# Kernel optimization log

Hardware: AMD Instinct MI355X
Metric: run time of the kernel (lower is better)

## Reference

```python
import math
import jax, jax.numpy as jnp
from jax import lax
import numpy as np

D_MODEL = 2048
BATCH = 2
SEQ = 4096
DEPTH = 2

GRID_W = 64
CTX_LEN = 256
HEAD_DIM = 128
N_HEADS_NA = 6
N_HEADS_MLA = 5
N_HEADS_DIFF = 5
NA_KH = 8
NA_KW = 16
MLA_Q_RANK = 768
MLA_KV_RANK = 512
MLA_NOPE_DIM = 128
MLA_ROPE_DIM = 64
MLA_V_DIM = 128
DIFF_QK_DIM = HEAD_DIM // 2
FFN_DIM = 5632
N_MOD = 9
ROPE_THETA = 10000.0
NORM_EPS = 1e-6
Q_BLOCK = 128
NEG_INF = -1e30
NA_W = N_HEADS_NA * HEAD_DIM
MLA_W = N_HEADS_MLA * MLA_V_DIM
DIFF_W = N_HEADS_DIFF * HEAD_DIM
MIX_W = NA_W + MLA_W + DIFF_W
IN_SPLITS = (NA_W, NA_W, NA_W, MLA_Q_RANK, MLA_KV_RANK, MLA_ROPE_DIM, DIFF_W, DIFF_W, DIFF_W, D_MODEL, D_MODEL, D_MODEL)
IN_W = sum(IN_SPLITS)
NA_SCALE = HEAD_DIM ** -0.5
MLA_SCALE = (MLA_NOPE_DIM + MLA_ROPE_DIM) ** -0.5
DIFF_SCALE = DIFF_QK_DIM ** -0.5


def rmsnorm(x, g):
    xf = x.astype(jnp.float32)
    y = xf * lax.rsqrt(jnp.mean(xf * xf, axis=-1, keepdims=True) + NORM_EPS)
    return (y * g.astype(jnp.float32)).astype(x.dtype)


def modulate(x, g, shift, scale):
    return rmsnorm(x, g) * (1 + scale) + shift


def swiglu(h, w_in, w_out):
    a, b = jnp.split(h @ w_in, 2, axis=-1)
    return (jax.nn.silu(a) * b) @ w_out


def split_cols(p, sizes):
    return jnp.split(p, [int(i) for i in np.cumsum(sizes)[:-1]], axis=-1)


def to_heads(t, n_heads):
    return t.reshape(*t.shape[:2], n_heads, -1)


def rope_2d(x, rows, cols):
    half = x.shape[-1] // 2
    quarter = half // 2
    freqs = ROPE_THETA ** (-jnp.arange(quarter, dtype=jnp.float32) / quarter)

    def rotate(xp, pos):
        ang = pos.astype(jnp.float32)[:, None] * freqs
        cos = jnp.cos(ang)[:, None, :].astype(xp.dtype)
        sin = jnp.sin(ang)[:, None, :].astype(xp.dtype)
        x1, x2 = xp[..., :quarter], xp[..., quarter:]
        return jnp.concatenate([x1 * cos - x2 * sin, x1 * sin + x2 * cos], axis=-1)

    return jnp.concatenate([rotate(x[..., :half], rows), rotate(x[..., half:], cols)], axis=-1)


def scores(q, k, scale):
    return jnp.einsum('bqhd,bkhd->bhqk', q, k).astype(jnp.float32) * scale


def attend(q, k, v, scale):
    p = jax.nn.softmax(scores(q, k, scale), axis=-1).astype(v.dtype)
    return jnp.einsum('bhqk,bkhd->bqhd', p, v)


def diff_attend(q1, q2, k1, k2, v, lam, subln, lambda_init):
    p1 = jax.nn.softmax(scores(q1, k1, DIFF_SCALE), axis=-1)
    p2 = jax.nn.softmax(scores(q2, k2, DIFF_SCALE), axis=-1)
    o = jnp.einsum('bhqk,bkhd->bqhd', (p1 - lam * p2).astype(v.dtype), v)
    return rmsnorm(o, subln) * (1.0 - lambda_init)


def sweep_query_blocks(fn, *qs):
    B, S = qs[0].shape[:2]
    nb = S // Q_BLOCK
    blocks = tuple(jnp.moveaxis(q.reshape(B, nb, Q_BLOCK, *q.shape[2:]), 1, 0) for q in qs)
    out = lax.map(lambda xs: fn(*xs), blocks)
    out = jnp.moveaxis(out, 0, 1)
    return out.reshape(B, S, *out.shape[3:])


def neighbourhood_attention(q, k, v, k_ctx, v_ctx, rpb):
    B, S, H, Dh = q.shape
    rows_n = S // GRID_W
    kh = min(NA_KH, rows_n)
    kw = NA_KW
    r = jnp.arange(rows_n)
    col = jnp.arange(GRID_W)
    r0 = jnp.clip(r - kh // 2, 0, rows_n - kh)
    row_idx = r0[:, None] + jnp.arange(kh)[None, :]
    c0 = jnp.clip(col - kw // 2, 0, GRID_W - kw)
    col_ok = (col[None, :] >= c0[:, None]) & (col[None, :] < c0[:, None] + kw)
    grid = lambda t: t.reshape(B, rows_n, GRID_W, H, Dh)
    qg = grid(q)
    kg = jnp.take(grid(k), row_idx.reshape(-1), axis=1).reshape(B, rows_n, kh, GRID_W, H, Dh)
    vg = jnp.take(grid(v), row_idx.reshape(-1), axis=1).reshape(B, rows_n, kh, GRID_W, H, Dh)
    s_loc = jnp.einsum('brqhd,brjkhd->bhrqjk', qg, kg).astype(jnp.float32) * NA_SCALE
    row_off = row_idx - r[:, None] + (NA_KH - 1)
    col_off = jnp.clip(col[None, :] - col[:, None], -(NA_KW - 1), NA_KW - 1) + (NA_KW - 1)
    bias = rpb[:, row_off[:, None, :, None], col_off[None, :, None, :]]
    s_loc = jnp.where(col_ok[:, None, :], s_loc + bias.astype(jnp.float32), NEG_INF)
    n_loc = kh * GRID_W
    s_loc = s_loc.reshape(B, H, rows_n, GRID_W, n_loc)
    s_ctx = jnp.einsum('brqhd,bkhd->bhrqk', qg, k_ctx).astype(jnp.float32) * NA_SCALE
    p = jax.nn.softmax(jnp.concatenate([s_loc, s_ctx], axis=-1), axis=-1).astype(v.dtype)
    p_loc = p[..., :n_loc].reshape(B, H, rows_n, GRID_W, kh, GRID_W)
    o = (jnp.einsum('bhrqjk,brjkhd->brqhd', p_loc, vg)
         + jnp.einsum('bhrqk,bkhd->brqhd', p[..., n_loc:], v_ctx))
    return o.reshape(B, S, H * Dh)


def token_mixer(h, hc, w_in, na_rpb, mla_q_norm, mla_kv_norm, mla_w_uq, mla_w_ukv,
                diff_lambda, diff_subln, w_branch, w_out, lambda_init, rows, cols, with_ctx_out):
    p = split_cols(h @ w_in, IN_SPLITS)
    pc = split_cols(hc @ w_in, IN_SPLITS)

    na_q, na_k, na_v = (to_heads(t, N_HEADS_NA) for t in p[0:3])
    na_qc, na_kc, na_vc = (to_heads(t, N_HEADS_NA) for t in pc[0:3])
    o_na = neighbourhood_attention(na_q, na_k, na_v, na_kc, na_vc, na_rpb)

    def mla_queries(cq):
        return to_heads(rmsnorm(cq, mla_q_norm) @ mla_w_uq, N_HEADS_MLA)

    def mla_keys_values(ckv, k_pe):
        kv = to_heads(rmsnorm(ckv, mla_kv_norm) @ mla_w_ukv, N_HEADS_MLA)
        k_nope, v = kv[..., :MLA_NOPE_DIM], kv[..., MLA_NOPE_DIM:]
        k_pe = jnp.broadcast_to(k_pe, k_nope.shape[:-1] + (MLA_ROPE_DIM,))
        return jnp.concatenate([k_nope, k_pe], axis=-1), v

    mq = mla_queries(p[3])
    mq = jnp.concatenate([mq[..., :MLA_NOPE_DIM], rope_2d(mq[..., MLA_NOPE_DIM:], rows, cols)], axis=-1)
    mk, mv = mla_keys_values(p[4], rope_2d(p[5][:, :, None, :], rows, cols))
    mkc, mvc = mla_keys_values(pc[4], pc[5][:, :, None, :])
    mk_all = jnp.concatenate([mkc, mk], axis=1)
    mv_all = jnp.concatenate([mvc, mv], axis=1)
    o_mla = sweep_query_blocks(lambda qb: attend(qb, mk_all, mv_all, MLA_SCALE), mq)

    lam = (jnp.exp(jnp.sum(diff_lambda[0] * diff_lambda[1]))
           - jnp.exp(jnp.sum(diff_lambda[2] * diff_lambda[3])) + lambda_init)
    dq, dk, dv = (to_heads(t, N_HEADS_DIFF) for t in p[6:9])
    dqc, dkc, dvc = (to_heads(t, N_HEADS_DIFF) for t in pc[6:9])
    halves = lambda t: (t[..., :DIFF_QK_DIM], t[..., DIFF_QK_DIM:])
    rot = lambda t: rope_2d(t, rows, cols)
    dq1, dq2 = (rot(t) for t in halves(dq))
    dk1, dk2 = (rot(t) for t in halves(dk))
    dk1c, dk2c = halves(dkc)
    dk1_all = jnp.concatenate([dk1c, dk1], axis=1)
    dk2_all = jnp.concatenate([dk2c, dk2], axis=1)
    dv_all = jnp.concatenate([dvc, dv], axis=1)
    o_diff = sweep_query_blocks(
        lambda q1b, q2b: diff_attend(q1b, q2b, dk1_all, dk2_all, dv_all, lam, diff_subln, lambda_init),
        dq1, dq2)

    def merge(a, b, d, g_a, g_b, g_d):
        flat = lambda t: t.reshape(*t.shape[:2], -1)
        y = (jax.nn.sigmoid(g_a) * (flat(a) @ w_branch[:NA_W])
             + jax.nn.sigmoid(g_b) * (flat(b) @ w_branch[NA_W:NA_W + MLA_W])
             + jax.nn.sigmoid(g_d) * (flat(d) @ w_branch[NA_W + MLA_W:]))
        return y @ w_out

    out = merge(o_na, o_mla, o_diff, p[9], p[10], p[11])
    if not with_ctx_out:
        return out, None
    dq1c, dq2c = halves(dqc)
    oc = merge(attend(na_qc, na_kc, na_vc, NA_SCALE),
               attend(mla_queries(pc[3]), mkc, mvc, MLA_SCALE),
               diff_attend(dq1c, dq2c, dk1c, dk2c, dvc, lam, diff_subln, lambda_init),
               pc[9], pc[10], pc[11])
    return out, oc


def setup_inputs(seed: int = 0) -> dict:
    key = jax.random.key(seed)
    ks = jax.random.split(key, 20)
    nrm = lambda k, shape: jax.random.normal(k, shape, jnp.float32)
    w = lambda k, shape, fan_in, gain=1.0: nrm(k, shape) * (gain * fan_in ** -0.5)
    gn = lambda k, shape: 1.0 + 0.1 * nrm(k, shape)
    return {
        "x": nrm(ks[0], (BATCH, SEQ, D_MODEL)),
        "c": nrm(ks[1], (BATCH, D_MODEL)),
        "ctx": nrm(ks[2], (BATCH, CTX_LEN, D_MODEL)),
        "c_ctx": nrm(ks[3], (D_MODEL,)),
        "w_ada": w(ks[4], (DEPTH, D_MODEL, N_MOD * D_MODEL), D_MODEL, 0.5),
        "b_ada": 0.02 * nrm(ks[5], (DEPTH, N_MOD * D_MODEL)),
        "norm_w": gn(ks[6], (DEPTH, 3, D_MODEL)),
        "ffn_w_in": w(ks[7], (DEPTH, 2, D_MODEL, 2 * FFN_DIM), D_MODEL),
        "ffn_w_out": w(ks[8], (DEPTH, 2, FFN_DIM, D_MODEL), FFN_DIM),
        "w_in": w(ks[9], (DEPTH, D_MODEL, IN_W), D_MODEL),
        "na_rpb": 0.1 * nrm(ks[10], (DEPTH, N_HEADS_NA, 2 * NA_KH - 1, 2 * NA_KW - 1)),
        "mla_q_norm": gn(ks[11], (DEPTH, MLA_Q_RANK)),
        "mla_kv_norm": gn(ks[12], (DEPTH, MLA_KV_RANK)),
        "mla_w_uq": w(ks[13], (DEPTH, MLA_Q_RANK, N_HEADS_MLA * (MLA_NOPE_DIM + MLA_ROPE_DIM)), MLA_Q_RANK),
        "mla_w_ukv": w(ks[14], (DEPTH, MLA_KV_RANK, N_HEADS_MLA * (MLA_NOPE_DIM + MLA_V_DIM)), MLA_KV_RANK),
        "diff_lambda": 0.1 * nrm(ks[15], (DEPTH, 4, DIFF_QK_DIM)),
        "diff_subln": gn(ks[16], (DEPTH, HEAD_DIM)),
        "w_branch": w(ks[17], (DEPTH, MIX_W, D_MODEL), MIX_W),
        "w_out": w(ks[18], (DEPTH, D_MODEL, D_MODEL), D_MODEL),
        "final_norm": gn(ks[19], (D_MODEL,)),
    }
# ... rest of the reference not shown
```

## Files before the change

kernel.hip:

```cpp
#include <hip/hip_runtime.h>
#include <cstdio>
#include <cstdint>

#define GAS __attribute__((address_space(1)))
#define LAS __attribute__((address_space(3)))
typedef unsigned short bf16_t;
typedef short bf16x8 __attribute__((ext_vector_type(8)));
typedef float f32x4 __attribute__((ext_vector_type(4)));
typedef float f32x2 __attribute__((ext_vector_type(2)));
typedef unsigned u32x4 __attribute__((ext_vector_type(4)));
typedef unsigned u32x2 __attribute__((ext_vector_type(2)));

constexpr int D = 2048, NBATCH = 2, SEQ = 4096, DEPTH = 2, CTXL = 256, FF = 5632, NMOD = 9, GRIDW = 64;
constexpr int ML = NBATCH * SEQ;
constexpr int MC = NBATCH * CTXL;
constexpr int M = ML + MC;
constexpr int INW = 11712, MODLD = NMOD * D;
constexpr int NA_W = 768, MLA_W = 640, DF_W = 640, QRANK = 768, KVRANK = 512;
constexpr int H_NA = 6, H_MLA = 5, H_DF = 5;
constexpr float NORM_EPS = 1e-6f, LOG2E = 1.4426950408889634f;
constexpr float NA_SCALE = 0.08838834764831845f, MLA_SCALE = 0.07216878364870322f, DF_SCALE = 0.125f;
constexpr int NWAVES = 8, NTHREADS = 512;
constexpr int LDH = D + 64;
constexpr int LDX = D + 32;

constexpr size_t al256(size_t x) { return (x + 255) & ~(size_t)255; }
constexpr size_t WS_CTL = 0, CTL_ZERO_BYTES = 1u << 20;
constexpr int CW_TMO = 0, CW_AQ = 1024, CW_BAR = 4096, CW_WCV = 8192;
constexpr size_t WS_MOD = 65536;
constexpr size_t WS_SSQ = 524288;
constexpr int NFUSE = 3 * DEPTH;
constexpr size_t WS_SSQX = WS_SSQ + (size_t)DEPTH * 2 * M * 4;
constexpr size_t WS_PCNT = WS_SSQX + (size_t)NFUSE * ML * 4;
static_assert(WS_MOD + (size_t)DEPTH * 3 * MODLD * 4 <= WS_SSQ && WS_SSQX % 256 == 0 && WS_PCNT % 256 == 0 && WS_PCNT + (size_t)NFUSE * 32 * 256 <= CTL_ZERO_BYTES, "ctl map");
constexpr size_t WS_ROPE = CTL_ZERO_BYTES;
constexpr size_t WS_XS   = WS_ROPE + 8192;
constexpr size_t WS_H    = WS_XS   + al256((size_t)M * LDX * 4);
constexpr size_t WS_U    = WS_H    + al256((size_t)M * LDH * 2);
constexpr size_t WS_NAQ  = WS_U    + al256((size_t)M * FF * 2);
constexpr size_t WS_NAK  = WS_NAQ  + al256((size_t)M * 768 * 2);
constexpr size_t WS_CQ   = WS_NAK  + al256((size_t)M * 768 * 2);
constexpr size_t WS_CKV  = WS_CQ   + al256((size_t)M * 768 * 2);
constexpr size_t WS_DQ   = WS_CKV  + al256((size_t)M * 512 * 2);
constexpr size_t WS_DK   = WS_DQ   + al256((size_t)M * 640 * 2);
constexpr size_t WS_G    = WS_DK   + al256((size_t)M * 640 * 2);
constexpr size_t WS_VTIN = WS_G    + al256((size_t)M * 6144 * 2);
constexpr size_t WS_MQ   = WS_VTIN + al256((size_t)1536 * M * 2);
constexpr size_t WS_MK   = WS_MQ   + al256((size_t)M * 1024 * 2);
constexpr size_t WS_VTM  = WS_MK   + al256((size_t)M * 960 * 2);
constexpr size_t WS_OMIX = WS_VTM  + al256((size_t)768 * M * 2);
constexpr size_t WS_YF   = WS_OMIX + al256((size_t)M * D * 2);
constexpr size_t WS_Y    = WS_YF   + al256((size_t)M * LDX * 4);
constexpr size_t WS_WFI  = WS_Y    + al256((size_t)M * D * 2);
constexpr size_t WFI_SZ = (size_t)2 * FF * D * 2, WFO_SZ = (size_t)D * FF * 2, WIN_ROWS = 10496, WIN_SZ = WIN_ROWS * D * 2, WVT_SZ = (size_t)1536 * D * 2;
constexpr size_t WUQ_SZ = (size_t)1024 * 768 * 2, WUK_SZ = (size_t)768 * 512 * 2, WSQ_SZ = (size_t)D * D * 2;
constexpr size_t WS_WFO  = WS_WFI + 4 * WFI_SZ;
constexpr size_t WS_WIN  = WS_WFO + 4 * WFO_SZ;
constexpr size_t WS_WVT  = WS_WIN + 2 * WIN_SZ;
constexpr size_t WS_WUQ  = WS_WVT + 2 * WVT_SZ;
constexpr size_t WS_WUK  = WS_WUQ + 2 * WUQ_SZ;
constexpr size_t WS_WUV  = WS_WUK + 2 * WUK_SZ;
// ... 670 lines not shown
    for (int k = 0; k < 8; ++k) {
        const int x = (x0 + k) & 7, lo = x * NLC, n = (lo + NLC <= NI) ? NLC : (NI - lo);
        if (!((live >> x) & 1ull)) continue;
        for (;;) {
            unsigned b = 0u;
            if (lane == 0) b = __hip_atomic_fetch_add(ctr + 64 * x, (unsigned)WCV_TAKE, RLX_AGENT);
            b = (unsigned)__builtin_amdgcn_readfirstlane((int)b);
            if ((int)b >= n) break;
            const int cnt = (n - (int)b < WCV_TAKE) ? n - (int)b : WCV_TAKE, j0 = jlo + lo + (int)b;
            f32x4 va[8], vb[8], vc[8];
            if (cnt == WCV_TAKE) {
                CvItem ca = convert_decode(args, L, half, j0), cb = convert_decode(args, L, half, j0 + 1), cc = ca;
                cv_load(ca, lane, va); cv_load(cb, lane, vb);
                int i = 0;
                for (; i + 5 < WCV_TAKE; i += 3) {
                    cc = convert_decode(args, L, half, j0 + i + 2); cv_load(cc, lane, vc); cv_finish(F, ca, scr, lane, va);
                    ca = convert_decode(args, L, half, j0 + i + 3); cv_load(ca, lane, va); cv_finish(F, cb, scr, lane, vb);
                    cb = convert_decode(args, L, half, j0 + i + 4); cv_load(cb, lane, vb); cv_finish(F, cc, scr, lane, vc);
                }
                cc = convert_decode(args, L, half, j0 + WCV_TAKE - 1); cv_load(cc, lane, vc);
                cv_finish(F, ca, scr, lane, va); cv_finish(F, cb, scr, lane, vb); cv_finish(F, cc, scr, lane, vc);
            } else {
                for (int i = 0; i < cnt; ++i) { const CvItem ca = convert_decode(args, L, half, j0 + i); cv_load(ca, lane, va); cv_finish(F, ca, scr, lane, va); }
            }
        }
    }
}
__device__ __forceinline__ void p0_prologue(Frame& F, const Args& args, bool with_mod) {
    LAS float* scr = (LAS float*)(F.lds + RING_OFF + F.wave * 16384);
    const int gw = F.vcu * NWAVES + F.wave, NGW = F.G * NWAVES, lane = (tid_of(F.wave) & 63);
    if (with_mod)
    {
        float* mod = wsp<float>(F, WS_MOD);
        constexpr int NCH = MODLD / 256, NKS = D / 32, NIT = DEPTH * NKS * NCH;
        for (int it = gw; it < NIT; it += NGW) {
            const int l = it / (NKS * NCH), r = it % (NKS * NCH), ks = r / NCH, cc = r % NCH, n = cc * 256 + 4 * lane;
            f32x4 a0 = {0.f, 0.f, 0.f, 0.f}, a1 = a0, a2 = a0;
            const float* wp = args.in[I_WADA] + ((size_t)l * D + (size_t)ks * 32) * MODLD + n;
#pragma unroll 16
            for (int kk = 0; kk < 32; ++kk) { const int k = ks * 32 + kk; const f32x4 w = *(const f32x4*)(wp + (size_t)kk * MODLD);
                const float s0 = silu_f(args.in[I_C][k]), s1 = silu_f(args.in[I_C][D + k]), s2 = silu_f(args.in[I_CCTX][k]);
                a0 = a0 + w * s0; a1 = a1 + w * s1; a2 = a2 + w * s2; }
            if (ks == 0) { const f32x4 b = *(const f32x4*)(args.in[I_BADA] + (size_t)l * MODLD + n); a0 = a0 + b; a1 = a1 + b; a2 = a2 + b; }
            float* mp = mod + (size_t)l * 3 * MODLD + n;
#pragma unroll
            for (int e = 0; e < 4; ++e) { atomic_add_f32(mp + e, a0[e]); atomic_add_f32(mp + MODLD + e, a1[e]); atomic_add_f32(mp + 2 * MODLD + e, a2[e]); }
        }
    }
    for (int j = gw; j < wcv::NH0 - wcv::I_FO; j += NGW) convert_item(F, args, 0, 0, j < wcv::I_FI ? j : j + wcv::I_FO, scr, lane);
    {
        const int gtid = (F.vcu * NWAVES + F.wave) * 64 + lane, gth = F.G * NTHREADS;
        for (int l = 0; l < DEPTH; ++l) {
            zero_rows(wsp<bf16_t>(F, WS_WIN + (size_t)l * WIN_SZ) + (size_t)4160 * D, (size_t)192 * D, gtid, gth);
            zero_rows(wsp<bf16_t>(F, WS_WVT + (size_t)l * WVT_SZ) + (size_t)1408 * D, (size_t)128 * D, gtid, gth);
            zero_rows(wsp<bf16_t>(F, WS_WUQ + (size_t)l * WUQ_SZ) + (size_t)960 * 768, (size_t)64 * 768, gtid, gth);
            zero_rows(wsp<bf16_t>(F, WS_WUK + (size_t)l * WUK_SZ) + (size_t)640 * 512, (size_t)128 * 512, gtid, gth);
            zero_rows(wsp<bf16_t>(F, WS_WUV + (size_t)l * WUK_SZ) + (size_t)640 * 512, (size_t)128 * 512, gtid, gth);
        }
    }
}

__device__ __forceinline__ void norm_mod_phase(Frame& F, const float* g, const float* shift0, const float* scale0, int row_lo, int nrows, int nsplit, const float* xin_lat = nullptr, const float* xin_ctx = nullptr) {
    const int gw = F.vcu * NWAVES + F.wave, NGW = F.G * NWAVES, lane = (tid_of(F.wave) & 63);
    float* xs = wsp<float>(F, WS_XS); bf16_t* H = wsp<bf16_t>(F, WS_H);
    for (int m = row_lo + gw; m < nrows; m += NGW) {
        const int mr = m < SEQ ? 0 : (m < ML ? 1 : 2);
        const f32x4* xr = (const f32x4*)(xin_lat ? (m < ML ? xin_lat + (size_t)m * D : xin_ctx + (size_t)(m - ML) * D) : xs + (size_t)m * LDX) + lane;
        const f32x4* g4 = (const f32x4*)g + lane; const f32x4* sh4 = (const f32x4*)(shift0 + (size_t)mr * MODLD) + lane; const f32x4* sc4 = (const f32x4*)(scale0 + (size_t)mr * MODLD) + lane;
        f32x4 v[8], gv[8], shv[8], scv[8]; float s = 0.f;
#pragma unroll
        for (int j = 0; j < 8; ++j) v[j] = xr[64 * j];
#pragma unroll
        for (int j = 0; j < 8; ++j) { gv[j] = g4[64 * j]; shv[j] = sh4[64 * j]; scv[j] = sc4[64 * j]; }
        if (m >= ML && (nsplit > 0 || xin_lat)) {
            const f32x4* pr = (const f32x4*)(wsp<float>(F, WS_PART) + (size_t)(m - ML) * LDX) + lane;
            for (int sp = 0; sp < nsplit; ++sp) {
#pragma unroll
                for (int j = 0; j < 8; ++j) v[j] = v[j] + pr[(size_t)sp * (MC * LDX / 4) + 64 * j]; }
            f32x4* xw = (f32x4*)(xs + (size_t)m * LDX) + lane;
#pragma unroll
            for (int j = 0; j < 8; ++j) xw[64 * j] = v[j];
        }
// ... 424 lines not shown
            if (actP) { A2_SETKC(scur); A2_QK(sA0, sA1, ti, 0); A2_PSM(sA0, sA1); }
            A2_WAITN(0); A2_BAR();
            sprv = scur; scur = snxt; snxt = snxt == 2 * STG ? 0 : snxt + STG;
        }
        if (actP) { A2_SETVC(sprv); A2_FSM_PV(sA0, sA1, 0); }
    }
#undef A2_SETKC
#undef A2_SETVC
    asm volatile("" ::: "memory"); __builtin_amdgcn_s_barrier(); asm volatile("" ::: "memory");
#undef A2_TOK0
#undef A2_DMA
#undef A2_WAITN
#undef A2_BAR
#undef A2_KRD
#undef A2_VRD
#undef A2_ACTIVE
#undef A2_QK
#undef A2_LDK4
#undef A2_MMK4
#undef A2_LDV4
#undef A2_MMV4
#undef A2_SCHED
#undef A2_PSM
#undef A2_FSM_PV
#undef A2_LDVK
#undef A2_MMVK
#undef A2_EXP8
#if ATTN_PRIO
    __builtin_amdgcn_s_setprio(0);
#endif
    const float il = 1.0f / lrun;
    const int lane_e = lane_id(), q_e = lane_e & 31, h2_e = lane_e >> 5, qrow_e = u.qrow0 + 32 * w + q_e;
    if (TYPE == 2) {
        float* dst = (float*)(ws + WS_DTMP) + ((size_t)u.pass * M + qrow_e) * 640 + u.h * 128 + 4 * h2_e;
#pragma unroll
        for (int d0 = 0; d0 < 4; ++d0)
#pragma unroll
            for (int i = 0; i < 4; ++i) { f32x4 v = {o[d0][4 * i] * il, o[d0][4 * i + 1] * il, o[d0][4 * i + 2] * il, o[d0][4 * i + 3] * il}; *(f32x4*)(dst + 32 * d0 + 8 * i) = v; }
    } else {
        bf16_t* dst = A.omix + (size_t)qrow_e * D + (TYPE == 0 ? 0 : 768) + u.h * 128 + 4 * h2_e;
#pragma unroll
        for (int d0 = 0; d0 < 4; ++d0)
#pragma unroll
            for (int i = 0; i < 4; ++i) { u32x2 v; v.x = cvtpk_c(o[d0][4 * i] * il, o[d0][4 * i + 1] * il); v.y = cvtpk_c(o[d0][4 * i + 2] * il, o[d0][4 * i + 3] * il); *(u32x2*)(dst + 32 * d0 + 8 * i) = v; }
    }
}
#ifndef ATTN_V2
#define ATTN_V2 1
#endif
__device__ __forceinline__ bool attn_unit_decode(int x, int i, bool with_ctx, AUnit& u) {
    u.pass = 0; u.isctx = 0; u.g = 0;
    if (i < 20) { const int item = 5 * x + (i >> 2), pair = item >> 2, qb = 4 * (item & 3) + (i & 3); u.type = 1; u.b = pair / 5; u.h = pair % 5; u.qrow0 = u.b * SEQ + 256 * qb; return true; } i -= 20;
    if (i < 40) { const int item = 5 * x + (i >> 3), pair = item >> 2, qb = 4 * (item & 3) + ((i & 7) >> 1); u.type = 2; u.b = pair / 5; u.h = pair % 5; u.pass = i & 1; u.qrow0 = u.b * SEQ + 256 * qb; return true; } i -= 40;
    if (i < 24) { const int item = 6 * x + (i >> 2), pair = item >> 2, g = 4 * (item & 3) + (i & 3); u.type = 0; u.b = pair / 6; u.h = pair % 6; u.g = g; u.qrow0 = u.b * SEQ + 256 * g; return true; } i -= 24;
    if (!with_ctx) return false;
    int c = x + 8 * i; u.isctx = 1;
    if (c < 10) { u.type = 1; u.b = c / 5; u.h = c % 5; u.qrow0 = ML + u.b * CTXL; return true; } c -= 10;
    if (c < 20) { u.type = 2; u.b = c / 10; u.h = (c >> 1) % 5; u.pass = c & 1; u.qrow0 = ML + u.b * CTXL; return true; } c -= 20;
    if (c < 12) { u.type = 0; u.b = c / 6; u.h = c % 6; u.qrow0 = ML + u.b * CTXL; return true; }
    return false;
}
__device__ __forceinline__ void attn_mfma_phase(Frame& F, const AttnCtx& A, bool with_ctx, gu32* qheads, int type_mask = 7) {
    volatile LAS unsigned* slot = F.MISC;
    const int x0 = (int)(xb_xcc_id() & 7u);
    for (int k = 0; k < 8; ++k) {
        const int x = (x0 + k) & 7;
        if (k == 1) {
            const int t = tid_of(F.wave);
            if (t < 8) { const unsigned hv = __hip_atomic_load(qheads + 64 * t, RLX_AGENT); slot[32 + t] = ((int)hv < 84 + (with_ctx ? (t < 2 ? 6 : 5) : 0)) ? 1u : 0u; }
            __syncthreads();
        }
        if (k >= 1 && slot[32 + x] == 0u) continue;
        for (;;) {
            if (tid_of(F.wave) == 0) slot[0] = __hip_atomic_fetch_add(qheads + 64 * x, 1u, RLX_AGENT);
            __syncthreads();
            const int ui = (int)slot[0];
            AUnit u;
            const bool ok = attn_unit_decode(x, ui, with_ctx, u);
            if (ok && ((type_mask >> u.type) & 1)) {
#if ATTN_V2
                if (u.type == 1) attn_mfma_unit2<1>(A, F.ws, F.lds + RING_OFF, tid_of(F.wave), u);
                else if (u.type == 2) attn_mfma_unit2<2>(A, F.ws, F.lds + RING_OFF, tid_of(F.wave), u);
                else attn_mfma_unit2<0>(A, F.ws, F.lds + RING_OFF, tid_of(F.wave), u);
#else
                if (u.type == 1) attn_mfma_unit<1>(A, F.ws, F.lds + RING_OFF, tid_of(F.wave), u);
                else if (u.type == 2) attn_mfma_unit<2>(A, F.ws, F.lds + RING_OFF, tid_of(F.wave), u);
                else attn_mfma_unit<0>(A, F.ws, F.lds + RING_OFF, tid_of(F.wave), u);
#endif
            }
            __syncthreads();
            if (!ok) break;
        }
    }
}
__device__ __forceinline__ void diff_combine_phase(Frame& F, const AttnCtx& A, int nrows, bool zero_ctx_y) {
    const int gw = F.vcu * NWAVES + F.wave, NGW = F.G * NWAVES, lane = (tid_of(F.wave) & 63);
    const float* t1 = (const float*)(F.ws + WS_DTMP); const float* t2 = t1 + (size_t)M * 640;
    const float g0 = A.subln[2 * lane], g1 = A.subln[2 * lane + 1];
    if (zero_ctx_y) {
        unsigned long long* yz = (unsigned long long*)(F.ws + WS_Y + (size_t)ML * D * 2);
        const unsigned long long z = (unsigned long long)(unsigned)opaque_v(0);
        for (int i = gw * 64 + lane; i < MC * D * 2 / 8; i += NGW * 64) __hip_atomic_store(yz + i, z, __ATOMIC_RELAXED, __HIP_MEMORY_SCOPE_AGENT);
    }
    for (int row = gw; row < nrows; row += NGW) {
        const size_t off = (size_t)row * 640 + 2 * lane;
        f32x2 a[H_DF], b[H_DF];
#pragma unroll
        for (int h = 0; h < H_DF; ++h) { a[h] = *(const f32x2*)(t1 + off + h * 128); b[h] = *(const f32x2*)(t2 + off + h * 128); }
#pragma unroll
        for (int h = 0; h < H_DF; ++h) {
            const float r0 = a[h][0] - A.lam * b[h][0], r1 = a[h][1] - A.lam * b[h][1];
            const float ssq = wave_sum(r0 * r0 + r1 * r1); const float rr = (1.0f / sqrtf(ssq * (1.0f / 128.0f) + NORM_EPS)) * A.one_m_li;
            *(unsigned*)(A.omix + (size_t)row * D + 1408 + h * 128 + 2 * lane) = pk2(r0 * rr * g0, r1 * rr * g1);
        }
    }
}
#ifndef PROBE_PRO
#define PROBE_PRO 0
#endif
#ifndef PROBE_FFNIN
#define PROBE_FFNIN 0
#endif
#ifndef PROBE_ATTN
#define PROBE_ATTN 0
#endif
#ifndef PROBE_NULLEPI
#define PROBE_NULLEPI 0
#endif
#ifndef PROBE_FFNOUT
#define PROBE_FFNOUT 0
#endif
#ifndef PROBE_NORM
#define PROBE_NORM 0
#endif
#ifndef PROBE_INPROJ
#define PROBE_INPROJ 0
#endif
#ifndef PROBE_MLAUP
#define PROBE_MLAUP 0
#endif
#ifndef PROBE_MERGE
#define PROBE_MERGE 0
#endif
#ifndef PROBE_BAR
#define PROBE_BAR 0
#endif
#ifndef ATTN_NAIVE
#define ATTN_NAIVE 0
#endif
#ifndef WCV_RES
#define WCV_RES 5632
#endif
#ifndef WCV_CONV
#define WCV_CONV 8
#endif
#ifndef MK_SPLIT
#define MK_SPLIT 0
#endif
__global__ void __launch_bounds__(NTHREADS, 2) dit_fwd(Args args) {
    extern __shared__ __attribute__((aligned(16))) unsigned char lds[];
    Frame F;
    F.lds = (LAS unsigned char*)lds;
    F.MISC = (volatile LAS unsigned*)(F.lds + MISC_OFF);
    F.wave = __builtin_amdgcn_readfirstlane((int)threadIdx.x >> 6);
    F.G = gridDim.x; { const int bx = blockIdx.x; F.vcu = (F.G % 8 == 0) ? (bx % 8) * (F.G / 8) + bx / 8 : bx; }
    F.ws = args.ws; F.ctl = (gu32*)(args.ws + WS_CTL);
    for (int u = (int)threadIdx.x; u < (LDS_BYTES - LDSCTL_OFF) / 4; u += NTHREADS) ((LAS unsigned*)(F.lds + LDSCTL_OFF))[u] = 0u;
    __syncthreads();
    { LAS float* rc = (LAS float*)(F.lds + ROPE_LDS);
      for (int i = (int)threadIdx.x; i < 1024; i += NTHREADS) { const int pos = i >> 4, fi = i & 15; const float fr = powf(10000.0f, -(float)fi / 16.0f); const float ang = (float)pos * fr; rc[i] = cosf(ang); rc[1024 + i] = sinf(ang); } }
    XcdBarrier bar; bar.bar = (unsigned*)(F.ctl + CW_BAR); bar.x = 0; bar.st = nullptr; bar.wave = F.wave;
    if (!MK_SPLIT) bar = xcd_barrier_post((unsigned*)(F.ctl + CW_BAR), F.MISC + 8, F.wave);
    const int lo = args.ph_lo, hi = args.ph_hi; int ph = 0;
#define PH_BEGIN if (lo <= ph && ph < hi) {
#define PH_END   if (!MK_SPLIT) xcd_barrier(bar); } ++ph;

    float* mod = wsp<float>(F, WS_MOD);
    const int G = F.G, cid = (int)blockIdx.x;
    LAS unsigned char* ring = F.lds + RING_OFF;

    PH_BEGIN p0_prologue(F, args, true); PH_END
#if PROBE_PRO
    PH_BEGIN p0_prologue(F, args, false); PH_END
#endif

    for (int s = 0; s < 2 * DEPTH; ++s) {
        const int l = s >> 1, j = s & 1, li = s;
        const bool last = (l == DEPTH - 1);
        const float* modl = mod + (size_t)l * 3 * MODLD;
        const int nM_f = (j == 1 && last) ? 32 : 34;
        if (s == 0) { PH_BEGIN norm_mod_phase(F, args.in[I_NORMW] + (size_t)(l * 3) * D, modl, modl + D, 0, M, 0, args.in[I_X], args.in[I_CTX]); PH_END }
        else if (nM_f == 34) { PH_BEGIN { if (j == 0) ctx_norm_phase<11>(F, args.in[I_NORMW] + (size_t)(l * 3) * D, modl, modl + D); else ctx_norm_phase<8>(F, args.in[I_NORMW] + (size_t)(l * 3 + 2) * D, modl + 6 * D, modl + 7 * D); } PH_END }
        PH_BEGIN {
            pg8::Gemm g{wsp<bf16_t>(F, WS_H), wsp<bf16_t>(F, WS_WFI + (size_t)li * WFI_SZ)};
            pg8::SegSched S; S.init(0, nM_f, FF / 128, G, cid, 0, D / 64);
            pg8::EpiSwiGLU E{wsp<bf16_t>(F, WS_U)};
            { const int rem = (nM_f * (FF / 128)) % G; int cL = 0, cH = 0, cslot = 0, clo = 0, chi = 0;
              if (s == 0) { cslot = 2048; clo = wcv::I_FI; chi = wcv::I_FI + wcv::I_FO; }
              else if (s == 1) { cL = 1; cslot = 3584; clo = wcv::NH0 - WCV_RES; chi = wcv::NH0; }
              else if (s == 2) { cL = 1; cH = 1; cslot = 4096; clo = wcv::NH1 - wcv::I_FO - WCV_RES; chi = wcv::NH1 - wcv::I_FO; }
              if (chi > clo && (rem == 0 || cid >= rem)) { convert_fill(F, args, cL, cH, F.ctl + CW_WCV + cslot, clo, chi); __syncthreads(); } }
            pg8::gemm_phase<pg8::EpiSwiGLU, pg8::SegSched, LDH, D>(ring, g, S, E, F.wave);
            if (s == 2 * DEPTH - 1) convert_fill(F, args, DEPTH - 1, 1, F.ctl + CW_WCV + 1024, wcv::NH1 - wcv::I_FO, wcv::NH1);
        } PH_END
#if PROBE_FFNIN
        PH_BEGIN {
            pg8::Gemm g{wsp<bf16_t>(F, WS_H), wsp<bf16_t>(F, WS_WFI + (size_t)li * WFI_SZ)};
            pg8::SegSched S; S.init(0, nM_f, FF / 128, G, cid, 0, PROBE_FFNIN);
#if PROBE_NULLEPI
            pg8::EpiNull E{wsp<float>(F, WS_YF)};
            pg8::gemm_phase<pg8::EpiNull, pg8::SegSched, LDH, D>(ring, g, S, E, F.wave);
#else
            pg8::EpiSwiGLU E{wsp<bf16_t>(F, WS_YF)};
            pg8::gemm_phase<pg8::EpiSwiGLU, pg8::SegSched, LDH, D>(ring, g, S, E, F.wave);
#endif
        } PH_END
#endif
        PH_BEGIN {
            pg8::Gemm g{wsp<bf16_t>(F, WS_U), wsp<bf16_t>(F, WS_WFO + (size_t)li * WFO_SZ)};
            pg8::ResidSched<11, 512> S; S.init(D / 256, G, cid, FF / 64, nM_f == 34);
            const bool fin = (j == 1 && last);
            const float* ng = fin ? args.in[I_FNORM] : (j == 0 ? args.in[I_NORMW] + (size_t)(l * 3 + 1) * D : args.in[I_NORMW] + (size_t)((l + 1) * 3) * D);
            const float* nsh = j == 0 ? modl + 3 * D : (fin ? modl : mod + (size_t)(l + 1) * 3 * MODLD);
            pg8::EpiResidNorm E{F.ws, modl + (j ? 8 : 2) * D, ng, nsh, fin ? args.out : nullptr, s == 0 ? args.in[I_X] : nullptr, 0.5f, 3 * l + (j ? 2 : 0)};
            pg8::gemm_phase<pg8::EpiResidNorm, pg8::ResidSched<11, 512>, FF, FF>(ring, g, S, E, F.wave);
        } PH_END
        if (j == 0) {
            const int nM_o = last ? 32 : 34;
            pg8::ProjCtx pc{F.ws, l, 0, F.lds};
            PH_BEGIN ctx_norm_phase<11>(F, args.in[I_NORMW] + (size_t)(l * 3 + 1) * D, modl + 3 * D, modl + 4 * D); PH_END
            int nmove; { const int tot = (last ? 32 : 34) * 41 + (last ? 18 : 0) + 204, ex = tot % G; nmove = (tot > G && ex > 0 && ex <= 204 && 3 * ex <= G) ? ex : 0; }
            PH_BEGIN {
                pg8::InProjSched S1; S1.init(last, G, cid); const int U1 = S1.total();
                { pg8::Gemm g{wsp<bf16_t>(F, WS_H), wsp<bf16_t>(F, WS_WIN + (size_t)l * WIN_SZ)};
// ... 35 lines not shown
                  pg8::SegSched S; S.init(nmove == 0 ? U1 : U2, 3, 34, GS, cid, 0, 8); if (!small) S.lim = 0;
                  pg8::EpiVT<1> E{wsp<bf16_t>(F, WS_VTM), wsp<float>(F, WS_SSQ) + (size_t)(2 * l + 1) * M};
                  pg8::gemm_phase<pg8::EpiVT<1>, pg8::SegSched, 512, 512>(ring, g, S, E, F.wave); }
            } PH_END
#if PROBE_MLAUP
            PH_BEGIN {
                constexpr int U1 = 34 * 4, U2 = U1 + 34 * 3;
                { pg8::Gemm g{wsp<bf16_t>(F, WS_CQ), wsp<bf16_t>(F, WS_WUQ + (size_t)l * WUQ_SZ)};
                  pg8::SegSched S; S.init(0, 34, 4, G, cid, 0, 12);
                  pg8::EpiProj<1> E{pc};
                  pg8::gemm_phase<pg8::EpiProj<1>, pg8::SegSched, 768, 768>(ring, g, S, E, F.wave); }
                { pg8::Gemm g{wsp<bf16_t>(F, WS_CKV), wsp<bf16_t>(F, WS_WUK + (size_t)l * WUK_SZ)};
                  pg8::SegSched S; S.init(U1, 34, 3, G, cid, 0, 8);
                  pg8::EpiProj<2> E{pc};
                  pg8::gemm_phase<pg8::EpiProj<2>, pg8::SegSched, 512, 512>(ring, g, S, E, F.wave); }
                { pg8::Gemm g{wsp<bf16_t>(F, WS_WUV + (size_t)l * WUK_SZ), wsp<bf16_t>(F, WS_CKV)};
                  pg8::SegSched S; S.init(U2, 3, 34, G, cid, 0, 8);
                  pg8::EpiVT<1> E{wsp<bf16_t>(F, WS_VTM), wsp<float>(F, WS_SSQ) + (size_t)(2 * l + 1) * M};
                  pg8::gemm_phase<pg8::EpiVT<1>, pg8::SegSched, 512, 512>(ring, g, S, E, F.wave); }
            } PH_END
#endif
#define MAKE_ACTX() \
                const float lambda_init = (l == 0) ? 0.2f : 0.35550907f;        \
                const float* dl = args.in[I_DLAM] + (size_t)l * 256; \
                const int ln = (tid_of(F.wave) & 63); \
                const float s01 = wave_sum(dl[ln] * dl[64 + ln]), s23 = wave_sum(dl[128 + ln] * dl[192 + ln]); \
                AttnCtx A{wsp<bf16_t>(F, WS_NAQ), wsp<bf16_t>(F, WS_NAK), wsp<bf16_t>(F, WS_DQ), wsp<bf16_t>(F, WS_DK), wsp<bf16_t>(F, WS_MQ), wsp<bf16_t>(F, WS_MK), \
                          wsp<bf16_t>(F, WS_VTIN), wsp<bf16_t>(F, WS_VTM), wsp<bf16_t>(F, WS_OMIX), args.in[I_RPB] + (size_t)l * 6 * 15 * 31, args.in[I_SUBLN] + (size_t)l * 128, \
                          expf(s01) - expf(s23) + lambda_init, 1.0f - lambda_init};
#if ATTN_NAIVE
            PH_BEGIN { MAKE_ACTX() attn_naive_phase(F, A, !last); } PH_END
#else
            PH_BEGIN { MAKE_ACTX()
                       for (int it = ((cid >> 3) < WCV_CONV) ? 0 : 1; it < 2; ++it) {
                           if (it == 1) attn_mfma_phase(F, A, !last, F.ctl + CW_AQ + 512 * l);
                           for (int q = (l == 0 ? 0 : 1); q < 2; ++q)
                               convert_fill(F, args, q, q == 0 ? 1 : l, F.ctl + CW_WCV + (q == 0 ? 1536 : 512 * l), 0, q == 0 ? wcv::NH1 : (l == 0 ? wcv::NH0 : wcv::NH1 - wcv::I_FO) - WCV_RES); } } PH_END
#if PROBE_ATTN
            PH_BEGIN { MAKE_ACTX() attn_mfma_phase(F, A, !last, F.ctl + CW_AQ + 512 * (l + 2), PROBE_ATTN); } PH_END
#endif
            PH_BEGIN { MAKE_ACTX() diff_combine_phase(F, A, last ? ML : M, !last); } PH_END
#endif
#undef MAKE_ACTX
            PH_BEGIN {
                pg8::Gemm g{wsp<bf16_t>(F, WS_OMIX), wsp<bf16_t>(F, WS_WBR + (size_t)l * WSQ_SZ)};
                pg8::MergeSched S; S.init(G, cid, nM_o == 34);
                pg8::EpiMerge E{F.ws};
                pg8::gemm_phase<pg8::EpiMerge, pg8::MergeSched, D, D>(ring, g, S, E, F.wave);
            } PH_END
            PH_BEGIN {
                pg8::Gemm g{wsp<bf16_t>(F, WS_Y), wsp<bf16_t>(F, WS_WO + (size_t)l * WSQ_SZ)};
                pg8::ResidSched<8, 256> S; S.init(D / 256, G, cid, D / 64, nM_o == 34);
                pg8::EpiResidNorm E{F.ws, modl + 5 * D, args.in[I_NORMW] + (size_t)(l * 3 + 2) * D, modl + 6 * D, nullptr, nullptr, 1.0f, 3 * l + 1};
                pg8::gemm_phase<pg8::EpiResidNorm, pg8::ResidSched<8, 256>, D, D>(ring, g, S, E, F.wave);
            } PH_END
        }
    }
#if PROBE_BAR
    for (int pb = 0; pb < 32; ++pb) { PH_BEGIN PH_END }
#endif
#undef PH_BEGIN
#undef PH_END
}
constexpr int N_PHASES = 1 + 2 * DEPTH * 3 + DEPTH * (ATTN_NAIVE ? 6 : 7) + 1;

extern "C" void kernel_launch(void* const* d_in, const int* in_sizes, int n_in, void* d_out, int out_size, void* d_ws, size_t ws_size, hipStream_t stream) {
    static int grid = 0;
    if (grid == 0) {
        if (n_in != 20 || in_sizes[0] != ML * D || out_size != ML * D || ws_size < WS_END) { fprintf(stderr, "kernel_launch: unexpected shapes (n_in %d, in0 %d, out %d, ws %zu < %zu); nothing launched\n", n_in, n_in > 0 ? in_sizes[0] : -1, out_size, ws_size, (size_t)WS_END); grid = -1; return; }
        int dev = 0, cus = 0, per_cu = 0;
        if (hipGetDevice(&dev) != hipSuccess || hipDeviceGetAttribute(&cus, hipDeviceAttributeMultiprocessorCount, dev) != hipSuccess) { grid = -1; return; }
        if (hipFuncSetAttribute((const void*)dit_fwd, hipFuncAttributeMaxDynamicSharedMemorySize, LDS_BYTES) != hipSuccess) { fprintf(stderr, "kernel_launch: hipFuncSetAttribute failed\n"); grid = -1; return; }
        if (hipOccupancyMaxActiveBlocksPerMultiprocessor(&per_cu, (const void*)dit_fwd, NTHREADS, LDS_BYTES) != hipSuccess || per_cu < 1)
            fprintf(stderr, "kernel_launch: note: occupancy query reports %d workgroups per CU\n", per_cu);
        (void)hipGetLastError();
        grid = cus;
    }
    if (grid < 0) return;
    if (hipMemsetAsync((char*)d_ws + WS_CTL, 0, CTL_ZERO_BYTES, stream) != hipSuccess) { fprintf(stderr, "kernel_launch: hipMemsetAsync failed\n"); return; }
    Args a{};
    for (int i = 0; i < 20; ++i) a.in[i] = (const float*)d_in[i];
    a.out = (float*)d_out; a.ws = (unsigned char*)d_ws;
#if MK_SPLIT
    for (int p = 0; p < N_PHASES; ++p) { a.ph_lo = p; a.ph_hi = p + 1; hipLaunchKernelGGL(dit_fwd, dim3(grid), dim3(NTHREADS), LDS_BYTES, stream, a); }
#else
    a.ph_lo = 0; a.ph_hi = 1 << 20;
    hipLaunchKernelGGL(dit_fwd, dim3(grid), dim3(NTHREADS), LDS_BYTES, stream, a);
    const hipError_t le = hipPeekAtLastError();
    if (le != hipSuccess) fprintf(stderr, "kernel_launch: launch failed: %s\n", hipGetErrorName(le));
#endif
}
```

Measured before the change: 4.448 ms.

## Fuse differential-attention combine into attention epilogue and restructure adaLN reduction

Removes the separate diff_combine phase and its grid-wide barrier. Each differential-attention pass writes its output tile to the scratch buffer, then bumps a per-tile counter; whichever pass arrives second reads the other pass's tile, forms a - lambda*b, applies the sub-layer RMSNorm and writes bf16 into omix. The adaLN modulation GEMV now reduces the 8 waves of a workgroup through LDS before the atomic adds, which cuts global atomics. Weight-conversion work that was interleaved into the FFN phases is moved into the prologue and the attention phase. The counter handshake depends on correct memory ordering between passes, and the prologue now carries more conversion work.

New measurement: 4.331 ms (median of 2 runs). 2.6% less time.

```diff
diff --git a/kernel.hip b/kernel.hip
--- a/kernel.hip
+++ b/kernel.hip
@@ -26,7 +26,7 @@
 
 constexpr size_t al256(size_t x) { return (x + 255) & ~(size_t)255; }
 constexpr size_t WS_CTL = 0, CTL_ZERO_BYTES = 1u << 20;
-constexpr int CW_TMO = 0, CW_AQ = 1024, CW_BAR = 4096, CW_WCV = 8192;
+constexpr int CW_TMO = 0, CW_AQ = 1024, CW_BAR = 4096, CW_WCV = 8192, CW_DC = 12288;
 constexpr size_t WS_MOD = 65536;
 constexpr size_t WS_SSQ = 524288;
 constexpr int NFUSE = 3 * DEPTH;
@@ -763,22 +763,32 @@
     if (with_mod)
     {
         float* mod = wsp<float>(F, WS_MOD);
-        constexpr int NCH = MODLD / 256, NKS = D / 32, NIT = DEPTH * NKS * NCH;
-        for (int it = gw; it < NIT; it += NGW) {
-            const int l = it / (NKS * NCH), r = it % (NKS * NCH), ks = r / NCH, cc = r % NCH, n = cc * 256 + 4 * lane;
+        LAS float* red = (LAS float*)(F.lds + RING_OFF);
+        constexpr int NCH = MODLD / 256, NKG = D / 256, NGRP = DEPTH * NKG * NCH;
+        const int tid = tid_of(F.wave);
+        for (int gi = F.vcu; gi < NGRP; gi += F.G) {
+            const int l = gi / (NKG * NCH), r = gi % (NKG * NCH), kg = r / NCH, cc = r % NCH, n = cc * 256 + 4 * lane, ks = kg * 8 + F.wave;
             f32x4 a0 = {0.f, 0.f, 0.f, 0.f}, a1 = a0, a2 = a0;
             const float* wp = args.in[I_WADA] + ((size_t)l * D + (size_t)ks * 32) * MODLD + n;
 #pragma unroll 16
             for (int kk = 0; kk < 32; ++kk) { const int k = ks * 32 + kk; const f32x4 w = *(const f32x4*)(wp + (size_t)kk * MODLD);
                 const float s0 = silu_f(args.in[I_C][k]), s1 = silu_f(args.in[I_C][D + k]), s2 = silu_f(args.in[I_CCTX][k]);
                 a0 = a0 + w * s0; a1 = a1 + w * s1; a2 = a2 + w * s2; }
-            if (ks == 0) { const f32x4 b = *(const f32x4*)(args.in[I_BADA] + (size_t)l * MODLD + n); a0 = a0 + b; a1 = a1 + b; a2 = a2 + b; }
-            float* mp = mod + (size_t)l * 3 * MODLD + n;
-#pragma unroll
-            for (int e = 0; e < 4; ++e) { atomic_add_f32(mp + e, a0[e]); atomic_add_f32(mp + MODLD + e, a1[e]); atomic_add_f32(mp + 2 * MODLD + e, a2[e]); }
-        }
-    }
-    for (int j = gw; j < wcv::NH0 - wcv::I_FO; j += NGW) convert_item(F, args, 0, 0, j < wcv::I_FI ? j : j + wcv::I_FO, scr, lane);
+            LAS float* rw = red + F.wave * 768 + 4 * lane;
+            *(LAS f32x4*)rw = a0; *(LAS f32x4*)(rw + 256) = a1; *(LAS f32x4*)(rw + 512) = a2;
+            __syncthreads();
+            for (int v = tid; v < 768; v += NTHREADS) {
+                float sum = 0.f;
+#pragma unroll
+                for (int w = 0; w < NWAVES; ++w) sum += red[w * 768 + v];
+                const int row = v >> 8, col = cc * 256 + (v & 255);
+                if (kg == 0) sum += args.in[I_BADA][(size_t)l * MODLD + col];
+                atomic_add_f32(mod + (size_t)l * 3 * MODLD + (size_t)row * MODLD + col, sum);
+            }
+            __syncthreads();
+        }
+    }
+        for (int j = gw; j < wcv::NH0; j += NGW) convert_item(F, args, 0, 0, j, scr, lane);
     {
         const int gtid = (F.vcu * NWAVES + F.wave) * 64 + lane, gth = F.G * NTHREADS;
         for (int l = 0; l < DEPTH; ++l) {
@@ -1269,11 +1279,63 @@
     const float il = 1.0f / lrun;
     const int lane_e = lane_id(), q_e = lane_e & 31, h2_e = lane_e >> 5, qrow_e = u.qrow0 + 32 * w + q_e;
     if (TYPE == 2) {
-        float* dst = (float*)(ws + WS_DTMP) + ((size_t)u.pass * M + qrow_e) * 640 + u.h * 128 + 4 * h2_e;
+        __syncthreads();
+        LAS unsigned char* tb = lds + w * 16384;
 #pragma unroll
         for (int d0 = 0; d0 < 4; ++d0)
 #pragma unroll
-            for (int i = 0; i < 4; ++i) { f32x4 v = {o[d0][4 * i] * il, o[d0][4 * i + 1] * il, o[d0][4 * i + 2] * il, o[d0][4 * i + 3] * il}; *(f32x4*)(dst + 32 * d0 + 8 * i) = v; }
+            for (int i = 0; i < 4; ++i) {
+#pragma unroll
+                for (int e = 0; e < 4; ++e) o[d0][4 * i + e] *= il;
+                const f32x4 v = {o[d0][4 * i], o[d0][4 * i + 1], o[d0][4 * i + 2], o[d0][4 * i + 3]};
+                *(LAS f32x4*)(tb + ((q_e * 32 + ((8 * d0 + 2 * i + h2_e) ^ q_e)) << 4)) = v;
+            }
+        LDS_WAIT(); asm volatile("" ::: "memory");
+        {
+            GAS unsigned long long* drow = (GAS unsigned long long*)((float*)(ws + WS_DTMP) + ((size_t)u.pass * M + u.qrow0 + 32 * w) * 640 + u.h * 128) + lane_e;
+#pragma unroll
+            for (int r = 0; r < 32; ++r) {
+                const unsigned long long x = *(const LAS unsigned long long*)(tb + ((r * 32 + ((lane_e >> 1) ^ r)) << 4) + 8 * (lane_e & 1));
+                __hip_atomic_store(drow + (size_t)r * 320, x, RLX_AGENT);
+            }
+        }
+        asm volatile("s_waitcnt vmcnt(0)" ::: "memory");
+        __syncthreads();
+        volatile LAS unsigned* misc = (volatile LAS unsigned*)(lds + MISC_OFF);
+        if (w == 0 && lane_e == 0) {
+            gu32* cnt = (gu32*)(ws + WS_CTL) + CW_DC + (u.isctx ? 160 + u.b * 5 + u.h : (u.b * 5 + u.h) * 16 + ((u.qrow0 - u.b * SEQ) >> 8));
+            misc[1] = __hip_atomic_fetch_add(cnt, 1u, RLX_AGENT);
+        }
+        __syncthreads();
+        if (misc[1] & 1u) {
+            GAS unsigned long long* orow = (GAS unsigned long long*)((float*)(ws + WS_DTMP) + ((size_t)(1 - u.pass) * M + u.qrow0 + 32 * w) * 640 + u.h * 128) + lane_e;
+#pragma unroll
+            for (int hh = 0; hh < 2; ++hh) {
+                unsigned long long t[16];
+#pragma unroll
+                for (int r = 0; r < 16; ++r) t[r] = __hip_atomic_load(orow + (size_t)(16 * hh + r) * 320, RLX_AGENT);
+#pragma unroll
+                for (int r = 0; r < 16; ++r) { const int rr_ = 16 * hh + r; *(LAS unsigned long long*)(tb + ((rr_ * 32 + ((lane_e >> 1) ^ rr_)) << 4) + 8 * (lane_e & 1)) = t[r]; }
+            }
+            LDS_WAIT(); asm volatile("" ::: "memory");
+            const float ca = u.pass == 0 ? 1.0f : -A.lam, cb = u.pass == 0 ? -A.lam : 1.0f;
+            float ssq = 0.f;
+#pragma unroll
+            for (int d0 = 0; d0 < 4; ++d0)
+#pragma unroll
+                for (int i = 0; i < 4; ++i) { const f32x4 t = *(const LAS f32x4*)(tb + ((q_e * 32 + ((8 * d0 + 2 * i + h2_e) ^ q_e)) << 4));
+#pragma unroll
+                    for (int e = 0; e < 4; ++e) { const float r = ca * o[d0][4 * i + e] + cb * t[e]; o[d0][4 * i + e] = r; ssq += r * r; } }
+            ssq += __shfl_xor(ssq, 32);
+            const float rr = (1.0f / sqrtf(ssq * (1.0f / 128.0f) + NORM_EPS)) * A.one_m_li;
+            bf16_t* od = A.omix + (size_t)qrow_e * D + 1408 + u.h * 128 + 4 * h2_e; const float* gp = A.subln + 4 * h2_e;
+#pragma unroll
+            for (int d0 = 0; d0 < 4; ++d0)
+#pragma unroll
+                for (int i = 0; i < 4; ++i) { const f32x4 g = *(const f32x4*)(gp + 32 * d0 + 8 * i);
+                    u32x2 v; v.x = pk2(o[d0][4 * i] * rr * g[0], o[d0][4 * i + 1] * rr * g[1]); v.y = pk2(o[d0][4 * i + 2] * rr * g[2], o[d0][4 * i + 3] * rr * g[3]); *(u32x2*)(od + 32 * d0 + 8 * i) = v; }
+        }
+        __syncthreads();
     } else {
         bf16_t* dst = A.omix + (size_t)qrow_e * D + (TYPE == 0 ? 0 : 768) + u.h * 128 + 4 * h2_e;
 #pragma unroll
@@ -1330,27 +1392,11 @@
         }
     }
 }
-__device__ __forceinline__ void diff_combine_phase(Frame& F, const AttnCtx& A, int nrows, bool zero_ctx_y) {
+__device__ __forceinline__ void zero_ctx_y_rows(Frame& F) {
     const int gw = F.vcu * NWAVES + F.wave, NGW = F.G * NWAVES, lane = (tid_of(F.wave) & 63);
-    const float* t1 = (const float*)(F.ws + WS_DTMP); const float* t2 = t1 + (size_t)M * 640;
-    const float g0 = A.subln[2 * lane], g1 = A.subln[2 * lane + 1];
-    if (zero_ctx_y) {
-        unsigned long long* yz = (unsigned long long*)(F.ws + WS_Y + (size_t)ML * D * 2);
-        const unsigned long long z = (unsigned long long)(unsigned)opaque_v(0);
-        for (int i = gw * 64 + lane; i < MC * D * 2 / 8; i += NGW * 64) __hip_atomic_store(yz + i, z, __ATOMIC_RELAXED, __HIP_MEMORY_SCOPE_AGENT);
-    }
-    for (int row = gw; row < nrows; row += NGW) {
-        const size_t off = (size_t)row * 640 + 2 * lane;
-        f32x2 a[H_DF], b[H_DF];
-#pragma unroll
-        for (int h = 0; h < H_DF; ++h) { a[h] = *(const f32x2*)(t1 + off + h * 128); b[h] = *(const f32x2*)(t2 + off + h * 128); }
-#pragma unroll
-        for (int h = 0; h < H_DF; ++h) {
-            const float r0 = a[h][0] - A.lam * b[h][0], r1 = a[h][1] - A.lam * b[h][1];
-            const float ssq = wave_sum(r0 * r0 + r1 * r1); const float rr = (1.0f / sqrtf(ssq * (1.0f / 128.0f) + NORM_EPS)) * A.one_m_li;
-            *(unsigned*)(A.omix + (size_t)row * D + 1408 + h * 128 + 2 * lane) = pk2(r0 * rr * g0, r1 * rr * g1);
-        }
-    }
+    unsigned long long* yz = (unsigned long long*)(F.ws + WS_Y + (size_t)ML * D * 2);
+    const unsigned long long z = (unsigned long long)(unsigned)opaque_v(0);
+    for (int i = gw * 64 + lane; i < MC * D * 2 / 8; i += NGW * 64) __hip_atomic_store(yz + i, z, __ATOMIC_RELAXED, __HIP_MEMORY_SCOPE_AGENT);
 }
 #ifndef PROBE_PRO
 #define PROBE_PRO 0
@@ -1384,9 +1430,6 @@
 #endif
 #ifndef ATTN_NAIVE
 #define ATTN_NAIVE 0
-#endif
-#ifndef WCV_RES
-#define WCV_RES 5632
 #endif
 #ifndef WCV_CONV
 #define WCV_CONV 8
@@ -1432,11 +1475,6 @@
             pg8::Gemm g{wsp<bf16_t>(F, WS_H), wsp<bf16_t>(F, WS_WFI + (size_t)li * WFI_SZ)};
             pg8::SegSched S; S.init(0, nM_f, FF / 128, G, cid, 0, D / 64);
             pg8::EpiSwiGLU E{wsp<bf16_t>(F, WS_U)};
-            { const int rem = (nM_f * (FF / 128)) % G; int cL = 0, cH = 0, cslot = 0, clo = 0, chi = 0;
-              if (s == 0) { cslot = 2048; clo = wcv::I_FI; chi = wcv::I_FI + wcv::I_FO; }
-              else if (s == 1) { cL = 1; cslot = 3584; clo = wcv::NH0 - WCV_RES; chi = wcv::NH0; }
-              else if (s == 2) { cL = 1; cH = 1; cslot = 4096; clo = wcv::NH1 - wcv::I_FO - WCV_RES; chi = wcv::NH1 - wcv::I_FO; }
-              if (chi > clo && (rem == 0 || cid >= rem)) { convert_fill(F, args, cL, cH, F.ctl + CW_WCV + cslot, clo, chi); __syncthreads(); } }
             pg8::gemm_phase<pg8::EpiSwiGLU, pg8::SegSched, LDH, D>(ring, g, S, E, F.wave);
             if (s == 2 * DEPTH - 1) convert_fill(F, args, DEPTH - 1, 1, F.ctl + CW_WCV + 1024, wcv::NH1 - wcv::I_FO, wcv::NH1);
         } PH_END
@@ -1538,14 +1576,14 @@
             PH_BEGIN { MAKE_ACTX() attn_naive_phase(F, A, !last); } PH_END
 #else
             PH_BEGIN { MAKE_ACTX()
+                       if (!last) zero_ctx_y_rows(F);
                        for (int it = ((cid >> 3) < WCV_CONV) ? 0 : 1; it < 2; ++it) {
                            if (it == 1) attn_mfma_phase(F, A, !last, F.ctl + CW_AQ + 512 * l);
                            for (int q = (l == 0 ? 0 : 1); q < 2; ++q)
-                               convert_fill(F, args, q, q == 0 ? 1 : l, F.ctl + CW_WCV + (q == 0 ? 1536 : 512 * l), 0, q == 0 ? wcv::NH1 : (l == 0 ? wcv::NH0 : wcv::NH1 - wcv::I_FO) - WCV_RES); } } PH_END
+                               convert_fill(F, args, q, q == 0 ? 1 : l, F.ctl + CW_WCV + (q == 0 ? 1536 : 512 * l), 0, q == 0 ? wcv::NH1 : (l == 0 ? wcv::NH0 : wcv::NH1 - wcv::I_FO)); } } PH_END
 #if PROBE_ATTN
             PH_BEGIN { MAKE_ACTX() attn_mfma_phase(F, A, !last, F.ctl + CW_AQ + 512 * (l + 2), PROBE_ATTN); } PH_END
 #endif
-            PH_BEGIN { MAKE_ACTX() diff_combine_phase(F, A, last ? ML : M, !last); } PH_END
 #endif
 #undef MAKE_ACTX
             PH_BEGIN {
@@ -1568,7 +1606,7 @@
 #undef PH_BEGIN
 #undef PH_END
 }
-constexpr int N_PHASES = 1 + 2 * DEPTH * 3 + DEPTH * (ATTN_NAIVE ? 6 : 7) + 1;
+constexpr int N_PHASES = 1 + 2 * DEPTH * 3 + DEPTH * 6 + 1;
 
 extern "C" void kernel_launch(void* const* d_in, const int* in_sizes, int n_in, void* d_out, int out_size, void* d_ws, size_t ws_size, hipStream_t stream) {
     static int grid = 0;
```
